# Optimization experiments

Measured on AMD Instinct MI355X. Metric: run time of the kernel, lower is better.

## Reference

```python
import math
import jax, jax.numpy as jnp
from jax import lax

D_MODEL = 1024
BATCH = 8
SEQ = 8192
DEPTH = 2

GRID_W = 64
CTX_LEN = 256
N_MIXERS = 2
N_RWKV = (DEPTH + N_MIXERS - 1) // N_MIXERS
N_MLA = DEPTH // N_MIXERS
NORM_EPS = 1e-6
RWKV_HEAD = 64
RWKV_HEADS = D_MODEL // RWKV_HEAD
DECAY_LORA = 64
ICLR_LORA = 64
GN_EPS = 64e-5
N_DIR = 2
MLA_HEADS = 16
QK_NOPE = 64
QK_ROPE = 32
V_HEAD = 64
Q_LORA = 384
KV_LORA = 256
MLA_GATE = MLA_HEADS * V_HEAD
MLA_IN = Q_LORA + KV_LORA + QK_ROPE + MLA_GATE
ROPE_THETA = 10000.0
Q_BLOCK = 128


def rmsnorm(x, g, eps=NORM_EPS):
    xf = x.astype(jnp.float32)
    y = xf * lax.rsqrt(jnp.mean(xf * xf, axis=-1, keepdims=True) + eps)
    return (y * g.astype(jnp.float32)).astype(x.dtype)


def centred_shift(h):
    prev = jnp.pad(h[:, :-1], ((0, 0), (1, 0), (0, 0)))
    nxt = jnp.pad(h[:, 1:], ((0, 0), (0, 1), (0, 0)))
    return 0.5 * (prev + nxt) - h


def rwkv_prepare(h, mu, w_in, w0, w1, w2, a0, a1, a2, k_k, k_a):
    B, T, D = h.shape
    xx = centred_shift(h)
    lerp = lambda j: h + xx * mu[j]
    heads = lambda t: t.reshape(t.shape[:-1] + (RWKV_HEADS, RWKV_HEAD))
    r = heads(lerp(0) @ w_in[0])
    k = heads(lerp(1) @ w_in[1])
    v = heads(lerp(2) @ w_in[2])
    gate = lerp(3) @ w_in[3]
    xw, xa = lerp(4), lerp(5)
    wpre = w0[:, None, None, :] + jnp.einsum('nbtr,nrd->nbtd', jnp.tanh(jnp.einsum('btd,ndr->nbtr', xw, w1)), w2)
    wpre = wpre.astype(jnp.float32)
    logw = heads(-jnp.exp(-jax.nn.softplus(-wpre) - 0.5))
    a = heads(jax.nn.sigmoid(a0[:, None, None, :] + jnp.einsum('nbtr,nrd->nbtd', jnp.einsum('btd,ndr->nbtr', xa, a1), a2)))
    kkf = (k * k_k.reshape(RWKV_HEADS, RWKV_HEAD)).astype(jnp.float32)
    kk = (kkf / jnp.maximum(jnp.linalg.norm(kkf, axis=-1, keepdims=True), 1e-12)).astype(h.dtype)
    k_dir = k[None] * (1.0 + (a - 1.0) * k_a.reshape(RWKV_HEADS, RWKV_HEAD))
    b = kk[None] * a
    return r, logw, k_dir, v, -kk, b, gate


def orient_shared(t):
    return jnp.stack([t, jnp.flip(t, 1)])


def orient_dir(t):
    return jnp.stack([t[0], jnp.flip(t[1], 1)])


def wkv_scan(r, logw, k, v, a, b, s0):
    tm = lambda t: jnp.moveaxis(t.astype(jnp.float32), 2, 0)

    def step(s, inp):
        r_t, lw_t, k_t, v_t, a_t, b_t = inp
        sa = jnp.einsum('dbhij,dbhj->dbhi', s, a_t)
        s = s * jnp.exp(lw_t)[..., None, :] + sa[..., None] * b_t[..., None, :] + v_t[..., None] * k_t[..., None, :]
        return s, jnp.einsum('dbhij,dbhj->dbhi', s, r_t)

    s_fin, y = lax.scan(step, s0, (tm(r), tm(logw), tm(k), tm(v), tm(a), tm(b)))
    return jnp.moveaxis(y, 0, 2), s_fin


def rwkv_run(prep, s0):
    r, logw, k_dir, v, a_vec, b, gate = prep
    return wkv_scan(orient_shared(r), orient_dir(logw), orient_dir(k_dir), orient_shared(v),
                    orient_shared(a_vec), orient_dir(b), s0)


def rwkv_readout(y, prep, r_k, lnx_g, lnx_b, w_out):
    r, logw, k_dir, v, a_vec, b, gate = prep
    B, T, D = gate.shape
    yf = y[0] + jnp.flip(y[1], 1)
    mean = jnp.mean(yf, axis=-1, keepdims=True)
    var = jnp.mean(jnp.square(yf - mean), axis=-1, keepdims=True)
    yn = ((yf - mean) * lax.rsqrt(var + GN_EPS)).reshape(B, T, D).astype(gate.dtype) * lnx_g + lnx_b
    bonus = jnp.sum(r[None] * k_dir * r_k, axis=(0, -1))[..., None] * v
    o = (yn + bonus.reshape(B, T, D)) * jax.nn.silu(gate)
    return o @ w_out


def rwkv_mixer(h_x, h_c, mu, w_in, w0, w1, w2, a0, a1, a2, k_k, k_a, r_k, lnx_g, lnx_b, w_out, need_ctx):
    B = h_x.shape[0]
    p_c = rwkv_prepare(h_c, mu, w_in, w0, w1, w2, a0, a1, a2, k_k, k_a)
    p_x = rwkv_prepare(h_x, mu, w_in, w0, w1, w2, a0, a1, a2, k_k, k_a)
    s0 = jnp.zeros((N_DIR, B, RWKV_HEADS, RWKV_HEAD, RWKV_HEAD), jnp.float32)
    y_c, s_c = rwkv_run(p_c, s0)
    y_x, _ = rwkv_run(p_x, s_c)
    d_x = rwkv_readout(y_x, p_x, r_k, lnx_g, lnx_b, w_out)
    d_c = rwkv_readout(y_c, p_c, r_k, lnx_g, lnx_b, w_out) if need_ctx else None
    return d_x, d_c


def axial_rope_angles(T, rows):
    row = jnp.broadcast_to(jnp.arange(rows)[:, None], (rows, GRID_W)).reshape(T).astype(jnp.float32)
    col = jnp.broadcast_to(jnp.arange(GRID_W)[None, :], (rows, GRID_W)).reshape(T).astype(jnp.float32)
    n_axis = QK_ROPE // 2
    inv = 1.0 / (ROPE_THETA ** (jnp.arange(0, n_axis, 2, dtype=jnp.float32) / n_axis))
    ang = jnp.concatenate([row[:, None] * inv, col[:, None] * inv], axis=-1)
    return jnp.cos(ang), jnp.sin(ang)


def apply_rope(x, cos, sin):
    half = QK_ROPE // 2
    x1, x2 = x[..., :half], x[..., half:]
    c = cos[:, None, :].astype(x.dtype)
    s = sin[:, None, :].astype(x.dtype)
    return jnp.concatenate([x1 * c - x2 * s, x1 * s + x2 * c], axis=-1)


def mla_project(h, w_in, q_norm_g, w_qb, kv_norm_g, w_kvb, cos=None, sin=None):
    B, T, D = h.shape
    p = h @ w_in
    q_c, kv_c, k_pe, gate = jnp.split(p, [Q_LORA, Q_LORA + KV_LORA, Q_LORA + KV_LORA + QK_ROPE], axis=-1)
    q = (rmsnorm(q_c, q_norm_g) @ w_qb).reshape(B, T, MLA_HEADS, QK_NOPE + QK_ROPE)
    kv = (rmsnorm(kv_c, kv_norm_g) @ w_kvb).reshape(B, T, MLA_HEADS, QK_NOPE + V_HEAD)
    q_nope, q_pe = q[..., :QK_NOPE], q[..., QK_NOPE:]
    k_nope, v = kv[..., :QK_NOPE], kv[..., QK_NOPE:]
    k_pe = k_pe[:, :, None, :]
    if cos is not None:
        q_pe = apply_rope(q_pe, cos, sin)
        k_pe = apply_rope(k_pe, cos, sin)
    q = jnp.concatenate([q_nope, q_pe], axis=-1)
    k = jnp.concatenate([k_nope, jnp.broadcast_to(k_pe, (B, T, MLA_HEADS, QK_ROPE))], axis=-1)
    return q, k, v, gate


def attend(q, k, v):
    s = jnp.einsum('bqhd,bkhd->bhqk', q, k, preferred_element_type=jnp.float32) * (1.0 / math.sqrt(QK_NOPE + QK_ROPE))
    p = jax.nn.softmax(s, axis=-1).astype(v.dtype)
    return jnp.einsum('bhqk,bkhd->bqhd', p, v, preferred_element_type=jnp.float32).astype(q.dtype)


def mla_mixer(h_x, h_c, cos, sin, w_in, q_norm_g, w_qb, kv_norm_g, w_kvb, w_out, need_ctx):
    B, T, D = h_x.shape
    L = h_c.shape[1]
    q_x, k_x, v_x, g_x = mla_project(h_x, w_in, q_norm_g, w_qb, kv_norm_g, w_kvb, cos, sin)
    q_c, k_c, v_c, g_c = mla_project(h_c, w_in, q_norm_g, w_qb, kv_norm_g, w_kvb)
    k_all = jnp.concatenate([k_x, k_c], axis=1)
    v_all = jnp.concatenate([v_x, v_c], axis=1)
    qb = q_x.reshape(B, T // Q_BLOCK, Q_BLOCK, MLA_HEADS, QK_NOPE + QK_ROPE).swapaxes(0, 1)
    o = lax.map(lambda qblk: attend(qblk, k_all, v_all), qb)
    o = o.swapaxes(0, 1).reshape(B, T, MLA_GATE)
    d_x = (o * jax.nn.silu(g_x)) @ w_out
    d_c = None
    if need_ctx:
        o_c = attend(q_c, k_c, v_c).reshape(B, L, MLA_GATE)
        d_c = (o_c * jax.nn.silu(g_c)) @ w_out
    return d_x, d_c


def setup_inputs(seed: int = 0) -> dict:
    key = jax.random.key(seed)
    ks = iter(jax.random.split(key, 40))
    nrm = lambda shape, scale: scale * jax.random.normal(next(ks), shape, jnp.float32)
    D, NR, NM = D_MODEL, N_RWKV, N_MLA
    return {
        'x': nrm((BATCH, SEQ, D), 1.0),
        'c': nrm((BATCH, D), 1.0),
        'ctx': nrm((BATCH, CTX_LEN, D), 1.0),
        'c_ctx': nrm((D,), 1.0),
        'norm_g': 1.0 + nrm((DEPTH, D), 0.05),
        'mod_w': nrm((DEPTH, D, 3 * D), 0.5 * D ** -0.5),
        'mod_b': nrm((DEPTH, 3 * D), 0.05),
        'rwkv_mu': jax.random.uniform(next(ks), (NR, 6, D), jnp.float32),
        'rwkv_w_in': nrm((NR, 4, D, D), D ** -0.5),
        'rwkv_w0': jax.random.uniform(next(ks), (NR, N_DIR, D), jnp.float32, -6.0, -1.0),
        'rwkv_w1': nrm((NR, N_DIR, D, DECAY_LORA), D ** -0.5),
        'rwkv_w2': nrm((NR, N_DIR, DECAY_LORA, D), 0.5 * DECAY_LORA ** -0.5),
        'rwkv_a0': nrm((NR, N_DIR, D), 0.1),
        'rwkv_a1': nrm((NR, N_DIR, D, ICLR_LORA), D ** -0.5),
        'rwkv_a2': nrm((NR, N_DIR, ICLR_LORA, D), 0.5 * ICLR_LORA ** -0.5),
        'rwkv_k_k': 0.85 + nrm((NR, D), 0.05),
        'rwkv_k_a': 1.0 + nrm((NR, D), 0.05),
        'rwkv_r_k': nrm((NR, RWKV_HEADS, RWKV_HEAD), 0.1),
        'rwkv_lnx_g': 1.0 + nrm((NR, D), 0.05),
        'rwkv_lnx_b': nrm((NR, D), 0.02),
        'rwkv_w_out': nrm((NR, D, D), D ** -0.5),
        'mla_w_in': nrm((NM, D, MLA_IN), D ** -0.5),
        'mla_q_norm_g': 1.0 + nrm((NM, Q_LORA), 0.05),
        'mla_w_qb': nrm((NM, Q_LORA, MLA_HEADS * (QK_NOPE + QK_ROPE)), Q_LORA ** -0.5),
        'mla_kv_norm_g': 1.0 + nrm((NM, KV_LORA), 0.05),
        'mla_w_kvb': nrm((NM, KV_LORA, MLA_HEADS * (QK_NOPE + V_HEAD)), KV_LORA ** -0.5),
        'mla_w_out': nrm((NM, MLA_GATE, D), MLA_GATE ** -0.5),
        'final_g': 1.0 + nrm((D,), 0.05),
    }


def reference(x, c, ctx, c_ctx, norm_g, mod_w, mod_b, rwkv_mu, rwkv_w_in, rwkv_w0, rwkv_w1, rwkv_w2,
              rwkv_a0, rwkv_a1, rwkv_a2, rwkv_k_k, rwkv_k_a, rwkv_r_k, rwkv_lnx_g, rwkv_lnx_b, rwkv_w_out,
              mla_w_in, mla_q_norm_g, mla_w_qb, mla_kv_norm_g, mla_w_kvb, mla_w_out, final_g):
    T = x.shape[1]
    ROWS = T // GRID_W
    cos, sin = axial_rope_angles(T, ROWS)
    for i in range(DEPTH):
        last = i == DEPTH - 1
        mod_x = jax.nn.silu(c) @ mod_w[i] + mod_b[i]
        mod_c = jax.nn.silu(c_ctx) @ mod_w[i] + mod_b[i]
        sh_x, sc_x, g_x = jnp.split(mod_x[:, None, :], 3, axis=-1)
        sh_c, sc_c, g_c = jnp.split(mod_c, 3, axis=-1)
        h_x = rmsnorm(x, norm_g[i]) * (1.0 + sc_x) + sh_x
        h_c = rmsnorm(ctx, norm_g[i]) * (1.0 + sc_c) + sh_c
        j = i // N_MIXERS
        if i % N_MIXERS == 0:
            d_x, d_c = rwkv_mixer(h_x, h_c, rwkv_mu[j], rwkv_w_in[j], rwkv_w0[j], rwkv_w1[j], rwkv_w2[j],
                                  rwkv_a0[j], rwkv_a1[j], rwkv_a2[j], rwkv_k_k[j], rwkv_k_a[j], rwkv_r_k[j],
                                  rwkv_lnx_g[j], rwkv_lnx_b[j], rwkv_w_out[j], not last)
        else:
            d_x, d_c = mla_mixer(h_x, h_c, cos, sin, mla_w_in[j], mla_q_norm_g[j], mla_w_qb[j],
                                 mla_kv_norm_g[j], mla_w_kvb[j], mla_w_out[j], not last)
        x = x + g_x * d_x
        if not last:
            ctx = ctx + g_c * d_c
    return rmsnorm(x, final_g)
```

## Files before the change

### kernel.hip

```cpp
#include <hip/hip_runtime.h>
#include <hip/hip_cooperative_groups.h>
#include <cstdio>
#include <cstdint>
namespace cg = cooperative_groups;

typedef unsigned short bf16_t;
typedef short bf16x8 __attribute__((ext_vector_type(8)));
typedef short s16x4 __attribute__((ext_vector_type(4)));
typedef float f32x16 __attribute__((ext_vector_type(16)));
typedef float f32x4 __attribute__((ext_vector_type(4)));
typedef float f32x2 __attribute__((ext_vector_type(2)));
typedef unsigned u32x4 __attribute__((ext_vector_type(4)));
typedef unsigned u32x2 __attribute__((ext_vector_type(2)));

constexpr int D = 1024, NB = 8, T = 8192, L = 256, TL = T + L, NTOK = NB * TL;
constexpr int NTHR = 512;

constexpr size_t U = (size_t)NTOK * 1024 * 2;
constexpr size_t OFF_H = 0, OFF_R = U, OFF_K = 2 * U, OFF_V = 3 * U, OFF_G = 4 * U, OFF_Y0 = 5 * U, OFF_Y1 = 6 * U;
constexpr size_t OFF_LORA = 7 * U;
constexpr size_t OFF_BONUS = OFF_LORA + (size_t)NTOK * 256 * 2;
constexpr size_t OFF_WIN0 = OFF_BONUS + (size_t)2 * NTOK * 16 * 4;
constexpr size_t OFF_WOUT0 = OFF_WIN0 + (size_t)4352 * 1024 * 2;
constexpr size_t OFF_WIN1 = OFF_WOUT0 + (size_t)1024 * 1024 * 2;
constexpr size_t OFF_WQB = OFF_WIN1 + (size_t)1792 * 1024 * 2;
constexpr size_t OFF_WKVB = OFF_WQB + (size_t)1536 * 384 * 2;
constexpr size_t OFF_WOUT1 = OFF_WKVB + (size_t)2048 * 256 * 2;
constexpr size_t OFF_MOD = OFF_WOUT1 + (size_t)1024 * 1024 * 2;
constexpr size_t OFF_ROPE = OFF_MOD + (size_t)2 * 9 * 3072 * 4;
constexpr size_t OFF_CTX1 = OFF_ROPE + (size_t)128 * 8 * 2 * 4;
constexpr size_t WS_END = OFF_CTX1 + (size_t)2048 * 1024 * 4;
constexpr size_t OFF_QC = OFF_V;
constexpr size_t OFF_KVC = OFF_QC + (size_t)NTOK * 384 * 2;
constexpr size_t OFF_KPE = OFF_KVC + (size_t)NTOK * 256 * 2;
constexpr size_t OFF_G1 = OFF_G;
constexpr size_t OFF_Q = OFF_R;
constexpr size_t OFF_KV = OFF_Y0;

struct Params { const float* in[28]; float* out; unsigned char* ws; };

typedef __bf16 bf16x2_t __attribute__((ext_vector_type(2)));
__device__ __forceinline__ unsigned cvtpk(float lo, float hi) { f32x2 v = {lo, hi}; bf16x2_t b = __builtin_convertvector(v, bf16x2_t); return *(unsigned*)&b; }
__device__ __forceinline__ float bf2f(bf16_t u) { return __uint_as_float(((unsigned)u) << 16); }
__device__ __forceinline__ bf16_t f2bf(float f) { return (bf16_t)(cvtpk(f, 0.f) & 0xffffu); }
__device__ __forceinline__ float lo16(unsigned w) { return __uint_as_float(w << 16); }
__device__ __forceinline__ float hi16(unsigned w) { return __uint_as_float(w & 0xffff0000u); }
__device__ __forceinline__ void st_bf16x4(bf16_t* p, float a, float b, float c, float d) { u32x2 w = {cvtpk(a, b), cvtpk(c, d)}; *(u32x2*)p = w; }
__device__ __forceinline__ float wave_sum(float v) {
#pragma unroll
  for (int o = 32; o; o >>= 1) v += __shfl_xor(v, o);
  return v;
}
__device__ __forceinline__ float dpp_f(float v, const int ctrl_sel) {
  int r;
  if (ctrl_sel == 0) r = __builtin_amdgcn_update_dpp(0, __float_as_int(v), 0xB1, 0xF, 0xF, true);
  else if (ctrl_sel == 1) r = __builtin_amdgcn_update_dpp(0, __float_as_int(v), 0x4E, 0xF, 0xF, true);
  else r = __builtin_amdgcn_update_dpp(0, __float_as_int(v), 0x141, 0xF, 0xF, true);
  return __int_as_float(r);
}
__device__ __forceinline__ float red8(float v) { v += dpp_f(v, 0); v += dpp_f(v, 1); v += dpp_f(v, 2); return v; }
__device__ __forceinline__ int crow(int r, int hi) { return (r & 3) + 8 * (r >> 2) + 4 * hi; }
__device__ __forceinline__ float sigmoidf_(float x) { return 1.f / (1.f + __expf(-x)); }
#define MFMA(a, b, c) __builtin_amdgcn_mfma_f32_32x32x16_bf16((a), (b), (c), 0, 0, 0)

constexpr int G_LDT = 144;
constexpr int G_SSQ_OFF = 2 * (256 + 256) * G_LDT;
constexpr int LDS_BYTES = G_SSQ_OFF + 1024;

template <int AMODE, int BN, class Epi>
__device__ __forceinline__ void gemm_tile(const bf16_t* A, const int lda, const bf16_t* Bt, const int K, const int m0, const float* mu, char* lds, const Epi& epi) {
  constexpr int WN = BN / 64, MI = WN, NBR = BN / 64, G_STAGE = (256 + BN) * G_LDT;
  const int tid = threadIdx.x, lane = tid & 63, wid = tid >> 6, r32 = lane & 31, hi = lane >> 5;
  const int wm = wid / WN, wn = wid % WN;
  const int srow = tid >> 3, scc = (tid & 7) * 8;
  f32x16 acc[MI][2];
#pragma unroll
  for (int i = 0; i < MI; ++i)
#pragma unroll
    for (int j = 0; j < 2; ++j)
#pragma unroll
// ... 160 lines not shown
    bf16_t* p;
    if (gc < 384) p = QC + (size_t)row * 384 + gc;
    else if (gc < 640) p = KVC + (size_t)row * 256 + (gc - 384);
    else p = G1 + (size_t)row * 1024 + (gc - 768);
#pragma unroll
    for (int g = 0; g < 4; ++g) st_bf16x4(p + 8 * g, a[4 * g], a[4 * g + 1], a[4 * g + 2], a[4 * g + 3]);
  }
};

constexpr float AT_SCALE = 0.10206207261596575f;
constexpr float AT_THR = 8.f;
__device__ void tr_job(const float* src, int ld, int K, int N, bf16_t* dst, const float* kscale, char* lds, float gscale = 1.f) {
  float* tile = (float*)lds;
  const int tid = threadIdx.x, nK = K >> 6, nN = (N + 63) >> 6;
  for (int tIdx = blockIdx.x; tIdx < nK * nN; tIdx += gridDim.x) {
    const int k0 = (tIdx % nK) * 64, n0 = (tIdx / nK) * 64;
#pragma unroll
    for (int i = 0; i < 8; ++i) {
      const int kk = (tid >> 6) + 8 * i, nn = tid & 63;
      float v = 0.f;
      if (n0 + nn < N) { v = src[(size_t)(k0 + kk) * ld + n0 + nn] * gscale; if (kscale) v *= kscale[k0 + kk]; }
      tile[kk * 65 + nn] = v;
    }
    __syncthreads();
#pragma unroll
    for (int i = 0; i < 8; ++i) {
      const int nn = (tid >> 6) + 8 * i, kk = tid & 63;
      if (n0 + nn < N) dst[(size_t)(n0 + nn) * K + k0 + kk] = f2bf(tile[kk * 65 + nn]);
    }
    __syncthreads();
  }
}

__device__ void phase_prologue(const Params& p, char* lds) {
  unsigned char* ws = p.ws;
  bf16_t* WIN0 = (bf16_t*)(ws + OFF_WIN0);
  for (int j = 0; j < 4; ++j) tr_job(p.in[8] + (size_t)j * 1024 * 1024, 1024, 1024, 1024, WIN0 + (size_t)j * 1024 * 1024, nullptr, lds);
  for (int d = 0; d < 2; ++d) {
    tr_job(p.in[10] + (size_t)d * 1024 * 64, 64, 1024, 64, WIN0 + (size_t)(4096 + d * 64) * 1024, nullptr, lds);
    tr_job(p.in[13] + (size_t)d * 1024 * 64, 64, 1024, 64, WIN0 + (size_t)(4224 + d * 64) * 1024, nullptr, lds);
  }
  tr_job(p.in[20], 1024, 1024, 1024, (bf16_t*)(ws + OFF_WOUT0), nullptr, lds);
  bf16_t* WIN1 = (bf16_t*)(ws + OFF_WIN1);
  tr_job(p.in[21], 1696, 1024, 640, WIN1, nullptr, lds);
  tr_job(p.in[21] + 640, 1696, 1024, 32, WIN1 + (size_t)640 * 1024, nullptr, lds);
  tr_job(p.in[21] + 672, 1696, 1024, 1024, WIN1 + (size_t)768 * 1024, nullptr, lds);
  for (int i = blockIdx.x * NTHR + threadIdx.x; i < 96 * 1024; i += gridDim.x * NTHR) WIN1[(size_t)672 * 1024 + i] = 0;
  tr_job(p.in[23], 1536, 384, 1536, (bf16_t*)(ws + OFF_WQB), p.in[22], lds, AT_SCALE * 1.4426950408889634f);
  tr_job(p.in[25], 2048, 256, 2048, (bf16_t*)(ws + OFF_WKVB), p.in[24], lds);
  tr_job(p.in[26], 1024, 1024, 1024, (bf16_t*)(ws + OFF_WOUT1), nullptr, lds);
  {
    const int i = blockIdx.x * NTHR + threadIdx.x;
    if (i < 1024) {
      const float invf[8] = {1.f, 0.316227766016838f, 0.1f, 0.0316227766016838f, 0.01f, 0.00316227766016838f, 0.001f, 0.000316227766016838f};
      const int pos = i >> 3, m = i & 7;
      float inv = invf[0];
#pragma unroll
      for (int q = 1; q < 8; ++q) inv = (m == q) ? invf[q] : inv;
      const float ang = (float)pos * inv;
      const float kf = rintf(ang * 0.15915494309189535f);
      float r = fmaf(-kf, 6.28125f, ang);
      r = fmaf(-kf, 1.9353071795864769e-3f, r);
      float* rt = (float*)(ws + OFF_ROPE);
      rt[2 * i] = cosf(r); rt[2 * i + 1] = sinf(r);
    }
  }
  {
    float* sil = (float*)lds;
    float* red = sil + 9 * 1024;
    const int tid = threadIdx.x;
    for (int i = tid; i < 9 * 1024; i += NTHR) {
      const int bi = i >> 10, k = i & 1023;
      const float cv = bi < 8 ? p.in[1][bi * 1024 + k] : p.in[3][k];
      sil[i] = cv / (1.f + __expf(-cv));
    }
    __syncthreads();
    float* mod = (float*)(ws + OFF_MOD);
    for (int item = blockIdx.x; item < 192; item += gridDim.x) {
      const int l = item / 96, n0 = (item % 96) * 32, col = tid & 31, kg = tid >> 5;
      float acc[9];
#pragma unroll
      for (int bi = 0; bi < 9; ++bi) acc[bi] = 0.f;
      const float* wp = p.in[5] + ((size_t)l * 1024 + kg * 64) * 3072 + n0 + col;
// ... 98 lines not shown
#pragma unroll
  for (int i = 0; i < 4; ++i) g4[i] = *(const f32x4*)(p.in[4] + i * 256 + lane * 4);
  float mu[4][16];
#pragma unroll
  for (int j = 0; j < 4; ++j)
#pragma unroll
    for (int i = 0; i < 4; ++i) {
      const f32x4 m4 = *(const f32x4*)(p.in[7] + j * 1024 + i * 256 + lane * 4);
      mu[j][4 * i] = m4[0]; mu[j][4 * i + 1] = m4[1]; mu[j][4 * i + 2] = m4[2]; mu[j][4 * i + 3] = m4[3];
    }
  float hp[16], hc[16], hn[16];
  RowX xa, xb, xc;
  if (r0 > 0) { ld_row(p, r0 - 1, lane, xc); }
  ld_row(p, r0, lane, xa);
  if (r0 + 1 < NTOK) ld_row(p, r0 + 1, lane, xb);
  if (r0 > 0) fin_row(mod, g4, lane, xc, hp);
  else {
#pragma unroll
    for (int e = 0; e < 16; ++e) hp[e] = 0.f;
  }
  fin_row(mod, g4, lane, xa, hc);
  xa = xb;
  if (r0 + 2 < NTOK) ld_row(p, r0 + 2, lane, xb);
  for (int n = r0; n < r1; ++n) {
    const int t = n % TL;
    if (n + 3 < NTOK) ld_row(p, n + 3, lane, xc);
    if (n + 1 < NTOK) fin_row(mod, g4, lane, xa, hn);
    else {
#pragma unroll
      for (int e = 0; e < 16; ++e) hn[e] = 0.f;
    }
    const float fp = (t != 0 && t != T) ? 0.5f : 0.f, fn = (t != T - 1 && t != TL - 1) ? 0.5f : 0.f;
#pragma unroll
    for (int i = 0; i < 4; ++i) st_bf16x4(H + (size_t)n * 1024 + i * 256 + lane * 4, hc[4 * i], hc[4 * i + 1], hc[4 * i + 2], hc[4 * i + 3]);
#pragma unroll
    for (int j = 0; j < 4; ++j) {
      bf16_t* dst = lerp_base(p, j, n) + (size_t)n * 1024 + lane * 4;
#pragma unroll
      for (int i = 0; i < 4; ++i) {
        float o[4];
#pragma unroll
        for (int e = 0; e < 4; ++e) { const float c = hc[4 * i + e]; o[e] = c + (fp * hp[4 * i + e] + fn * hn[4 * i + e] - c) * mu[j][4 * i + e]; }
        st_bf16x4(dst + i * 256, o[0], o[1], o[2], o[3]);
      }
    }
#pragma unroll
    for (int e = 0; e < 16; ++e) { hp[e] = hc[e]; hc[e] = hn[e]; }
    xa = xb; xb = xc;
  }
}

__device__ void phase_final(float* out, const float* fg) {
  const int lane = threadIdx.x & 63, gw = blockIdx.x * 8 + (threadIdx.x >> 6), nw = gridDim.x * 8;
  f32x4 g4[4];
#pragma unroll
  for (int i = 0; i < 4; ++i) g4[i] = *(const f32x4*)(fg + i * 256 + lane * 4);
  f32x4 va[4], vb[4];
  if (gw < NB * T) {
#pragma unroll
    for (int i = 0; i < 4; ++i) va[i] = *(const f32x4*)(out + (size_t)gw * D + i * 256 + lane * 4); }
  for (int n = gw; n < NB * T; n += nw) {
    if (n + nw < NB * T) {
#pragma unroll
      for (int i = 0; i < 4; ++i) vb[i] = *(const f32x4*)(out + (size_t)(n + nw) * D + i * 256 + lane * 4); }
    float ss = 0.f;
#pragma unroll
    for (int i = 0; i < 4; ++i) ss += va[i][0] * va[i][0] + va[i][1] * va[i][1] + va[i][2] * va[i][2] + va[i][3] * va[i][3];
    ss = wave_sum(ss);
    const float rstd = rsqrtf(ss * (1.f / 1024.f) + 1e-6f);
#pragma unroll
    for (int i = 0; i < 4; ++i) {
      f32x4 o;
#pragma unroll
      for (int e = 0; e < 4; ++e) o[e] = va[i][e] * rstd * g4[i][e];
      *(f32x4*)(out + (size_t)n * D + i * 256 + lane * 4) = o;
    }
#pragma unroll
    for (int i = 0; i < 4; ++i) va[i] = vb[i];
  }
}

__device__ __forceinline__ int scan_row(int g, int d, int b) {
  if (g < L) { const int tt = d ? (L - 1 - g) : g; return b * TL + T + tt; }
  g -= L; const int tt = d ? (T - 1 - g) : g; return b * TL + tt;
}
constexpr int SC_WD = 0, SC_AR = 8192, SC_BK = SC_AR + 33 * 256, SC_VV = SC_BK + 32768, SC_BUF = SC_VV + 8192;
constexpr int SC_IC = 2 * SC_BUF, SC_YB = SC_IC + 8192, SC_DUMP = SC_YB + 2 * 33 * 256, SC_END = SC_DUMP + 256;
#define MFMA16(a, b, c) __builtin_amdgcn_mfma_f32_16x16x32_bf16((a), (b), (c), 0, 0, 0)
struct ScCoef { u32x4 a0, a1; f32x4 w0, w1, w2, w3; u32x4 k0, k1, k2, k3; float vi; };
__device__ __forceinline__ ScCoef sc_ld(const char* buf, int t, int arOff, int wOff, int bkOff, int vOff) {
  ScCoef c;
  const char* ar = buf + SC_AR + t * 256 + arOff;
  c.a0 = *(const u32x4*)(ar); c.a1 = *(const u32x4*)(ar + 64);
  const char* wd = buf + SC_WD + t * 256 + wOff;
  c.w0 = *(const f32x4*)(wd); c.w1 = *(const f32x4*)(wd + 64); c.w2 = *(const f32x4*)(wd + 128); c.w3 = *(const f32x4*)(wd + 192);
  const char* bk = buf + SC_BK + t * 1024 + bkOff;
  c.k0 = *(const u32x4*)(bk); c.k1 = *(const u32x4*)(bk + 256); c.k2 = *(const u32x4*)(bk + 512); c.k3 = *(const u32x4*)(bk + 768);
  c.vi = *(const float*)(buf + SC_VV + t * 256 + vOff);
  return c;
}
__device__ void phase_scan(const Params& p, char* lds) {
  unsigned char* ws = p.ws;
  const int tid = threadIdx.x, lane = tid & 63, wid = __builtin_amdgcn_readfirstlane(tid >> 6), r32 = lane & 31, hi = lane >> 5;
  const bf16_t* Rg = (const bf16_t*)(ws + OFF_R); const bf16_t* Kg = (const bf16_t*)(ws + OFF_K); const bf16_t* Vg = (const bf16_t*)(ws + OFF_V);
  const bf16_t* Lg = (const bf16_t*)(ws + OFF_LORA);
  constexpr int NCH = TL / 32;
  for (int sidx = blockIdx.x; sidx < 256; sidx += gridDim.x) {
    const int d = sidx >> 7, b = (sidx >> 4) & 7, h = sidx & 15;
    bf16_t* Yg = (bf16_t*)(ws + (d ? OFF_Y1 : OFF_Y0));
    if (wid < 4) {
      const int cw = wid, c16 = lane & 15, q = lane >> 4;
      const int arOff = (c16 & 1) * 128 + q * 16, wOff = q * 16, bkOff = c16 * 16, vOff = (cw * 16 + c16) * 4;
      f32x4 St0 = {0.f, 0.f, 0.f, 0.f}, St1 = St0, St2 = St0, St3 = St0;
      __syncthreads();
      __syncthreads();
      for (int c = 0; c < NCH; ++c) {
        const char* buf = lds + (c & 1) * SC_BUF;
        char* yb = (q == 0) ? (lds + SC_YB + (c & 1) * (33 * 256) + (cw * 16 + c16) * 4) : (lds + SC_DUMP + lane * 4);
        const int ystride = (q == 0) ? 256 : 0;
        ScCoef cur = sc_ld(buf, 0, arOff, wOff, bkOff, vOff);
#pragma unroll 1
        for (int half = 0; half < 2; ++half) {
#pragma unroll 4
          for (int tt = 0; tt < 16; ++tt) {
            const int t = half * 16 + tt;
            const ScCoef nxt = sc_ld(buf, t + 1, arOff, wOff, bkOff, vOff);
            u32x4 b1 = {cvtpk(St0[0], St0[1]), cvtpk(St0[2], St0[3]), cvtpk(St1[0], St1[1]), cvtpk(St1[2], St1[3])};
            u32x4 b2 = {cvtpk(St2[0], St2[1]), cvtpk(St2[2], St2[3]), cvtpk(St3[0], St3[1]), cvtpk(St3[2], St3[3])};
            f32x4 out = {0.f, 0.f, 0.f, 0.f};
            out = MFMA16(*(bf16x8*)&cur.a0, *(bf16x8*)&b1, out);
            out = MFMA16(*(bf16x8*)&cur.a1, *(bf16x8*)&b2, out);
            St0 *= cur.w0; St1 *= cur.w1; St2 *= cur.w2; St3 *= cur.w3;
            u32x4 bu = {q == 0 ? cvtpk(out[0], cur.vi) : 0u, 0u, 0u, 0u};
            St0 = MFMA16(*(bf16x8*)&cur.k0, *(bf16x8*)&bu, St0);
            St1 = MFMA16(*(bf16x8*)&cur.k1, *(bf16x8*)&bu, St1);
            St2 = MFMA16(*(bf16x8*)&cur.k2, *(bf16x8*)&bu, St2);
            St3 = MFMA16(*(bf16x8*)&cur.k3, *(bf16x8*)&bu, St3);
            *(float*)(yb + t * ystride) = out[1];
            cur = nxt;
          }
          if (half == 1) {
            u32x4 b1 = {cvtpk(St0[0], St0[1]), cvtpk(St0[2], St0[3]), cvtpk(St1[0], St1[1]), cvtpk(St1[2], St1[3])};
            u32x4 b2 = {cvtpk(St2[0], St2[1]), cvtpk(St2[2], St2[3]), cvtpk(St3[0], St3[1]), cvtpk(St3[2], St3[3])};
            f32x4 out = {0.f, 0.f, 0.f, 0.f};
            out = MFMA16(*(bf16x8*)&cur.a0, *(bf16x8*)&b1, out);
            out = MFMA16(*(bf16x8*)&cur.a1, *(bf16x8*)&b2, out);
            *(float*)(yb + 32 * ystride) = out[1];
          }
          __syncthreads();
        }
      }
    } else {
      const int pw = wid - 4, ptid = tid - 256;
      const int pstep = ptid >> 3, j0 = (ptid & 7) * 8;
      const int apos0 = (j0 >> 5) * 32 + (((j0 & 31) & 15) >> 2) * 8 + 4 * ((j0 & 31) >> 4), apos1 = apos0 + 8;
      float* Bg = (float*)(ws + OFF_BONUS) + (size_t)d * NTOK * 16;
      float kkc[8], kac[8], rkc[8];
#pragma unroll
      for (int e = 0; e < 8; ++e) { kkc[e] = p.in[15][h * 64 + j0 + e]; kac[e] = p.in[16][h * 64 + j0 + e]; rkc[e] = p.in[17][h * 64 + j0 + e]; }
      const int mat = pw >> 1, jh = pw & 1;
      bf16x8 w2f[4]; float bias;
      {
        const float* W2 = (mat ? p.in[14] : p.in[11]) + (size_t)d * 64 * 1024;
#pragma unroll
        for (int ks = 0; ks < 4; ++ks) {
          u32x4 w;
#pragma unroll
          for (int qq = 0; qq < 4; ++qq) {
            const int r0 = ks * 16 + 8 * hi + 2 * qq;
            w[qq] = cvtpk(W2[(size_t)r0 * 1024 + h * 64 + jh * 32 + r32], W2[(size_t)(r0 + 1) * 1024 + h * 64 + jh * 32 + r32]);
          }
          w2f[ks] = *(bf16x8*)&w;
        }
        bias = (mat ? p.in[12] : p.in[9])[d * 1024 + h * 64 + jh * 32 + r32];
      }
      u32x4 pR, pK, pV; bf16x8 pl[4];
      float kk[8], kr[8], rr[8];
      float* IC = (float*)(lds + SC_IC);
      auto prefetch = [&](int c) {
        const size_t row = (size_t)scan_row(c * 32 + pstep, d, b) * 1024 + h * 64 + j0;
        pR = *(const u32x4*)(Rg + row); pK = *(const u32x4*)(Kg + row); pV = *(const u32x4*)(Vg + row);
        const size_t lrow = (size_t)scan_row(c * 32 + r32, d, b);
#pragma unroll
        for (int ks = 0; ks < 4; ++ks) pl[ks] = *(const bf16x8*)(Lg + lrow * 256 + mat * 128 + d * 64 + ks * 16 + hi * 8);
      };
      auto stageA = [&](int c) {
        char* buf = lds + (c & 1) * SC_BUF;
        float* Wd = (float*)(buf + SC_WD); float* Vv = (float*)(buf + SC_VV); bf16_t* AR = (bf16_t*)(buf + SC_AR);
        f32x16 acc;
#pragma unroll
        for (int r = 0; r < 16; ++r) acc[r] = 0.f;
#pragma unroll
        for (int ks = 0; ks < 4; ++ks) acc = MFMA(pl[ks], w2f[ks], acc);
#pragma unroll
        for (int r = 0; r < 16; ++r) {
          const int step = crow(r, hi), j = jh * 32 + r32;
          const float sg = __builtin_amdgcn_rcpf(1.f + __expf(-(acc[r] + bias)));
          if (mat == 0) Wd[step * 64 + j] = __expf(-0.6065306597126334f * sg); else IC[step * 64 + j] = sg;
        }
        { u32x2 lo = {pR[0], pR[1]}, hi2 = {pR[2], pR[3]};
          *(u32x2*)(AR + (pstep + 1) * 128 + 64 + apos0) = lo; *(u32x2*)(AR + (pstep + 1) * 128 + 64 + apos1) = hi2; }
        float ss = 0.f;
#pragma unroll
        for (int w = 0; w < 4; ++w) {
          rr[2 * w] = lo16(pR[w]); rr[2 * w + 1] = hi16(pR[w]);
          kr[2 * w] = lo16(pK[w]); kr[2 * w + 1] = hi16(pK[w]);
        }
        f32x4 v0 = {lo16(pV[0]), hi16(pV[0]), lo16(pV[1]), hi16(pV[1])}, v1 = {lo16(pV[2]), hi16(pV[2]), lo16(pV[3]), hi16(pV[3])};
        *(f32x4*)(Vv + pstep * 64 + j0) = v0; *(f32x4*)(Vv + pstep * 64 + j0 + 4) = v1;
#pragma unroll
        for (int e = 0; e < 8; ++e) { kk[e] = kr[e] * kkc[e]; ss += kk[e] * kk[e]; }
        ss = red8(ss);
        const float inv = rsqrtf(fmaxf(ss, 1e-24f));
#pragma unroll
        for (int e = 0; e < 8; ++e) kk[e] *= inv;
      };
      auto stageB = [&](int c) {
        char* buf = lds + (c & 1) * SC_BUF;
        u32x4* BK = (u32x4*)(buf + SC_BK); bf16_t* AR = (bf16_t*)(buf + SC_AR);
        const f32x4 i0 = *(const f32x4*)(IC + pstep * 64 + j0), i1 = *(const f32x4*)(IC + pstep * 64 + j0 + 4);
        const float ic[8] = {i0[0], i0[1], i0[2], i0[3], i1[0], i1[1], i1[2], i1[3]};
        { u32x2 lo = {cvtpk(-kk[0], -kk[1]), cvtpk(-kk[2], -kk[3])}, hi2 = {cvtpk(-kk[4], -kk[5]), cvtpk(-kk[6], -kk[7])};
          *(u32x2*)(AR + pstep * 128 + apos0) = lo; *(u32x2*)(AR + pstep * 128 + apos1) = hi2; }
        float bs = 0.f;
#pragma unroll
        for (int e = 0; e < 8; ++e) {
          const float kd = kr[e] * (1.f + (ic[e] - 1.f) * kac[e]);
          u32x4 slot = {cvtpk(kk[e] * ic[e], kd), 0u, 0u, 0u};
          BK[pstep * 64 + j0 + e] = slot;
          bs += rr[e] * kd * rkc[e];
        }
        bs = red8(bs);
        if ((ptid & 7) == 0) Bg[(size_t)scan_row(c * 32 + pstep, d, b) * 16 + h] = bs;
      };
      auto writeout = [&](int c) {
        const float* Yb = (const float*)(lds + SC_YB + (c & 1) * (33 * 256)) + (pstep + 1) * 64 + j0;
        const f32x4 y0 = *(const f32x4*)(Yb), y1 = *(const f32x4*)(Yb + 4);
        u32x4 w = {cvtpk(y0[0], y0[1]), cvtpk(y0[2], y0[3]), cvtpk(y1[0], y1[1]), cvtpk(y1[2], y1[3])};
        *(u32x4*)(Yg + (size_t)scan_row(c * 32 + pstep, d, b) * 1024 + h * 64 + j0) = w;
      };
      prefetch(0);
      stageA(0);
      __syncthreads();
      stageB(0);
      prefetch(1);
      __syncthreads();
      for (int c = 0; c < NCH; ++c) {
        if (c >= 1) writeout(c - 1);
        if (c + 1 < NCH) stageA(c + 1);
        __syncthreads();
        if (c + 1 < NCH) { stageB(c + 1); if (c + 2 < NCH) prefetch(c + 2); }
        __syncthreads();
      }
      writeout(NCH - 1);
    }
    __syncthreads();
  }
}

__device__ void phase_readout(const Params& p) {
  unsigned char* ws = p.ws;
  const bf16_t* Y0 = (const bf16_t*)(ws + OFF_Y0); const bf16_t* Y1 = (const bf16_t*)(ws + OFF_Y1); const bf16_t* Vg = (const bf16_t*)(ws + OFF_V);
  bf16_t* G = (bf16_t*)(ws + OFF_G);
  const float* B0 = (const float*)(ws + OFF_BONUS); const float* B1 = B0 + (size_t)NTOK * 16;
  const int lane = threadIdx.x & 63, gw = blockIdx.x * 8 + (threadIdx.x >> 6), nw = gridDim.x * 8;
  const int c0 = lane * 16, hd = lane >> 2;
  float lg[16], lb[16];
#pragma unroll
  for (int e = 0; e < 16; ++e) { lg[e] = p.in[18][c0 + e]; lb[e] = p.in[19][c0 + e]; }
  for (int n = gw; n < NTOK; n += nw) {
    const size_t o = (size_t)n * 1024 + c0;
    float y[16], v[16], g[16];
#pragma unroll
    for (int q = 0; q < 2; ++q) {
      const u32x4 a = *(const u32x4*)(Y0 + o + 8 * q), bq = *(const u32x4*)(Y1 + o + 8 * q), vv = *(const u32x4*)(Vg + o + 8 * q), gg = *(const u32x4*)(G + o + 8 * q);
#pragma unroll
      for (int w = 0; w < 4; ++w) {
        y[8 * q + 2 * w] = lo16(a[w]) + lo16(bq[w]); y[8 * q + 2 * w + 1] = hi16(a[w]) + hi16(bq[w]);
        v[8 * q + 2 * w] = lo16(vv[w]); v[8 * q + 2 * w + 1] = hi16(vv[w]);
        g[8 * q + 2 * w] = lo16(gg[w]); g[8 * q + 2 * w + 1] = hi16(gg[w]);
      }
    }
    float s = 0.f;
#pragma unroll
    for (int e = 0; e < 16; ++e) s += y[e];
    s += dpp_f(s, 0); s += dpp_f(s, 1);
    const float mean = s * (1.f / 64.f);
    float q2 = 0.f;
#pragma unroll
    for (int e = 0; e < 16; ++e) { const float dlt = y[e] - mean; q2 += dlt * dlt; }
    q2 += dpp_f(q2, 0); q2 += dpp_f(q2, 1);
    const float rs = rsqrtf(q2 * (1.f / 64.f) + 64e-5f);
    const float bonus = B0[(size_t)n * 16 + hd] + B1[(size_t)n * 16 + hd];
    float r[16];
#pragma unroll
    for (int e = 0; e < 16; ++e) {
      const float yn = (y[e] - mean) * rs * lg[e] + lb[e];
      r[e] = (yn + bonus * v[e]) * (g[e] * sigmoidf_(g[e]));
    }
    u32x4 w0 = {cvtpk(r[0], r[1]), cvtpk(r[2], r[3]), cvtpk(r[4], r[5]), cvtpk(r[6], r[7])};
    u32x4 w1 = {cvtpk(r[8], r[9]), cvtpk(r[10], r[11]), cvtpk(r[12], r[13]), cvtpk(r[14], r[15])};
    *(u32x4*)(G + o) = w0; *(u32x4*)(G + o + 8) = w1;
  }
}

constexpr int AT_SHMV = 16384, AT_KROW = 208, AT_SHMK = 64 * AT_KROW;
constexpr int AT_KOFF = 2 * AT_SHMV, AT_WOFF = AT_KOFF + 2 * AT_SHMK;
#define SBAR() __builtin_amdgcn_sched_barrier(0)
__device__ __forceinline__ void at_partialSM(f32x16& p0, f32x16& p1, float& m_reg, float& alpha, bool force) {
  float pm = p0[0];
#pragma unroll
  for (int r = 1; r < 16; ++r) pm = fmaxf(pm, p0[r]);
#pragma unroll
  for (int r = 0; r < 16; ++r) pm = fmaxf(pm, p1[r]);
  { auto rr = __builtin_amdgcn_permlane32_swap(__float_as_uint(pm), __float_as_uint(pm), false, false);
    pm = fmaxf(__uint_as_float(rr[0]), __uint_as_float(rr[1])); }
  if (__builtin_expect(!force && __all(pm <= AT_THR * 1.4426950408889634f), 1)) { alpha = 1.f; }
  else {
    const float dlt = force ? pm : fmaxf(pm, 0.f);
    alpha = force ? 1.f : __builtin_amdgcn_exp2f(-dlt); m_reg += dlt;
#pragma unroll
    for (int r = 0; r < 16; ++r) { p0[r] -= dlt; p1[r] -= dlt; }
  }
#pragma unroll
  for (int r = 0; r < 16; ++r) p0[r] = __builtin_amdgcn_exp2f(p0[r]);
}
__device__ __forceinline__ void at_finishSM(f32x16& p0, f32x16& p1, float alpha, float& l_reg, bf16x8& pa0, bf16x8& pa1, bf16x8& pa2, bf16x8& pa3) {
#pragma unroll
  for (int r = 0; r < 16; ++r) p1[r] = __builtin_amdgcn_exp2f(p1[r]);
  float ps = 0;
#pragma unroll
  for (int r = 0; r < 16; ++r) ps += p0[r];
#pragma unroll
  for (int r = 0; r < 16; ++r) ps += p1[r];
  { auto rr = __builtin_amdgcn_permlane32_swap(__float_as_uint(ps), __float_as_uint(ps), false, false);
// ... 137 lines not shown
        const float gt = bf2f(gin[2 * r + d0]);
        Gw[(size_t)orow * 1024 + d0 * 32] = f2bf(o[d0][r] * rli[r] * gt * sigmoidf_(gt));
      }
    }
    __syncthreads();
#undef SLOAD
#undef SWRITE
#undef SWAIT
#undef RESC
  }
}

struct XcdWalk {
  int start, count, step, idx;
  __device__ __forceinline__ void init(int ntiles) {
    const int x = blockIdx.x & 7, base = ntiles >> 3, rem = ntiles & 7;
    count = base + (x < rem ? 1 : 0); start = x * base + (x < rem ? x : rem); step = gridDim.x >> 3; idx = blockIdx.x >> 3;
  }
  __device__ __forceinline__ bool next(int& o) { if (idx >= count) return false; o = start + idx; idx += step; return true; }
};
__device__ __forceinline__ void tile_mn(int o, int NT, int& mt, int& nt) { const int g = o >> 3; mt = (g / NT) * 8 + (o & 7); nt = g % NT; }

__global__ __launch_bounds__(NTHR, 1) void fwd_megakernel(Params p) {
  extern __shared__ __attribute__((aligned(16))) char lds[];
  cg::grid_group grid = cg::this_grid();
  unsigned char* ws = p.ws;
  bf16_t* H = (bf16_t*)(ws + OFF_H);
  float* mod = (float*)(ws + OFF_MOD);
  float* CTX1 = (float*)(ws + OFF_CTX1);

  phase_prologue(p, lds);
  grid.sync();
  phase_norm_lerp(p, mod);
  grid.sync();
  {
    const bf16_t* WIN0 = (const bf16_t*)(ws + OFF_WIN0);
    const int nbig = 264 * 16;
    XcdWalk wk; wk.init(nbig); int o;
    while (wk.next(o)) {
      EpiBf16 e; e.invK = 0.f;
      {
        int mt, jn; tile_mn(o, 16, mt, jn);
        const int j = jn >> 2, n4 = jn & 3, m0 = mt * 256;
        e.dst = (bf16_t*)(ws + OFF_R + (size_t)j * U); e.ldd = 1024; e.col0 = n4 * 256; e.act = 0; e.m0 = m0;
        gemm_tile<0, 256>(lerp_base(p, j, m0), 1024, WIN0 + (size_t)(j * 1024 + n4 * 256) * 1024, 1024, m0, nullptr, lds, e);
      }
    }
    wk.init(264 * 2);
    while (wk.next(o)) {
      EpiBf16 e; e.invK = 0.f;
      {
        int mt, n2; tile_mn(o, 2, mt, n2);
        const int nt = 32 + n2, m0 = mt * 256;
        e.dst = (bf16_t*)(ws + OFF_LORA); e.ldd = 256; e.col0 = (nt - 32) * 128; e.act = (nt == 32) ? 1 : 0; e.m0 = m0;
        gemm_tile<1, 128>(H, 1024, WIN0 + (size_t)nt * 128 * 1024, 1024, m0, p.in[7] + (nt - 28) * 1024, lds, e);
      }
    }
  }
  grid.sync();
  phase_scan(p, lds);
  grid.sync();
  phase_readout(p);
  grid.sync();
  {
    const bf16_t* A = (const bf16_t*)(ws + OFF_G); const bf16_t* W = (const bf16_t*)(ws + OFF_WOUT0);
    XcdWalk wk; wk.init(264 * 4); int o;
// ... 92 lines not shown
```

Measured before the change: 8.187 ms.

## Chunk-cumulative decay in RWKV scan, overlap weight transposes, prefetch and nontemporal stores

The RWKV chunked scan drops its per-step multiply of the state by the decay. Instead it precomputes cumulative decay products per chunk and folds them into the r, k and a/b operands, scaling the state by the total chunk decay only once at the end. The weight-transpose prologue is split off and run after norm/lerp without a grid sync in between, so the two phases overlap. The groupnorm epilogue now prefetches the next row's inputs, and the norm/lerp outputs use nontemporal stores. Dividing by cumulative decay products (via rcp) risks precision loss or overflow when decays are strong across a chunk.

```diff
diff --git a/kernel.hip b/kernel.hip
--- a/kernel.hip
+++ b/kernel.hip
@@ -46,6 +46,7 @@
 __device__ __forceinline__ float lo16(unsigned w) { return __uint_as_float(w << 16); }
 __device__ __forceinline__ float hi16(unsigned w) { return __uint_as_float(w & 0xffff0000u); }
 __device__ __forceinline__ void st_bf16x4(bf16_t* p, float a, float b, float c, float d) { u32x2 w = {cvtpk(a, b), cvtpk(c, d)}; *(u32x2*)p = w; }
+__device__ __forceinline__ void st_bf16x4_nt(bf16_t* p, float a, float b, float c, float d) { u32x2 w = {cvtpk(a, b), cvtpk(c, d)}; __builtin_nontemporal_store(w, (u32x2*)p); }
 __device__ __forceinline__ float wave_sum(float v) {
 #pragma unroll
   for (int o = 32; o; o >>= 1) v += __shfl_xor(v, o);
@@ -272,7 +273,7 @@
   }
 }
 
-__device__ void phase_prologue(const Params& p, char* lds) {
+__device__ void phase_weights(const Params& p, char* lds) {
   unsigned char* ws = p.ws;
   bf16_t* WIN0 = (bf16_t*)(ws + OFF_WIN0);
   for (int j = 0; j < 4; ++j) tr_job(p.in[8] + (size_t)j * 1024 * 1024, 1024, 1024, 1024, WIN0 + (size_t)j * 1024 * 1024, nullptr, lds);
@@ -289,6 +290,9 @@
   tr_job(p.in[23], 1536, 384, 1536, (bf16_t*)(ws + OFF_WQB), p.in[22], lds, AT_SCALE * 1.4426950408889634f);
   tr_job(p.in[25], 2048, 256, 2048, (bf16_t*)(ws + OFF_WKVB), p.in[24], lds);
   tr_job(p.in[26], 1024, 1024, 1024, (bf16_t*)(ws + OFF_WOUT1), nullptr, lds);
+}
+__device__ void phase_prologue(const Params& p, char* lds) {
+  unsigned char* ws = p.ws;
   {
     const int i = blockIdx.x * NTHR + threadIdx.x;
     if (i < 1024) {
@@ -453,7 +457,7 @@
     }
     const float fp = (t != 0 && t != T) ? 0.5f : 0.f, fn = (t != T - 1 && t != TL - 1) ? 0.5f : 0.f;
 #pragma unroll
-    for (int i = 0; i < 4; ++i) st_bf16x4(H + (size_t)n * 1024 + i * 256 + lane * 4, hc[4 * i], hc[4 * i + 1], hc[4 * i + 2], hc[4 * i + 3]);
+    for (int i = 0; i < 4; ++i) st_bf16x4_nt(H + (size_t)n * 1024 + i * 256 + lane * 4, hc[4 * i], hc[4 * i + 1], hc[4 * i + 2], hc[4 * i + 3]);
 #pragma unroll
     for (int j = 0; j < 4; ++j) {
       bf16_t* dst = lerp_base(p, j, n) + (size_t)n * 1024 + lane * 4;
@@ -462,7 +466,7 @@
         float o[4];
 #pragma unroll
         for (int e = 0; e < 4; ++e) { const float c = hc[4 * i + e]; o[e] = c + (fp * hp[4 * i + e] + fn * hn[4 * i + e] - c) * mu[j][4 * i + e]; }
-        st_bf16x4(dst + i * 256, o[0], o[1], o[2], o[3]);
+        st_bf16x4_nt(dst + i * 256, o[0], o[1], o[2], o[3]);
       }
     }
 #pragma unroll
@@ -508,13 +512,11 @@
 constexpr int SC_WD = 0, SC_AR = 8192, SC_BK = SC_AR + 33 * 256, SC_VV = SC_BK + 32768, SC_BUF = SC_VV + 8192;
 constexpr int SC_IC = 2 * SC_BUF, SC_YB = SC_IC + 8192, SC_DUMP = SC_YB + 2 * 33 * 256, SC_END = SC_DUMP + 256;
 #define MFMA16(a, b, c) __builtin_amdgcn_mfma_f32_16x16x32_bf16((a), (b), (c), 0, 0, 0)
-struct ScCoef { u32x4 a0, a1; f32x4 w0, w1, w2, w3; u32x4 k0, k1, k2, k3; float vi; };
+struct ScCoef { u32x4 a0, a1; u32x4 k0, k1, k2, k3; float vi; };
 __device__ __forceinline__ ScCoef sc_ld(const char* buf, int t, int arOff, int wOff, int bkOff, int vOff) {
   ScCoef c;
   const char* ar = buf + SC_AR + t * 256 + arOff;
   c.a0 = *(const u32x4*)(ar); c.a1 = *(const u32x4*)(ar + 64);
-  const char* wd = buf + SC_WD + t * 256 + wOff;
-  c.w0 = *(const f32x4*)(wd); c.w1 = *(const f32x4*)(wd + 64); c.w2 = *(const f32x4*)(wd + 128); c.w3 = *(const f32x4*)(wd + 192);
   const char* bk = buf + SC_BK + t * 1024 + bkOff;
   c.k0 = *(const u32x4*)(bk); c.k1 = *(const u32x4*)(bk + 256); c.k2 = *(const u32x4*)(bk + 512); c.k3 = *(const u32x4*)(bk + 768);
   c.vi = *(const float*)(buf + SC_VV + t * 256 + vOff);
@@ -551,7 +553,6 @@
             f32x4 out = {0.f, 0.f, 0.f, 0.f};
             out = MFMA16(*(bf16x8*)&cur.a0, *(bf16x8*)&b1, out);
             out = MFMA16(*(bf16x8*)&cur.a1, *(bf16x8*)&b2, out);
-            St0 *= cur.w0; St1 *= cur.w1; St2 *= cur.w2; St3 *= cur.w3;
             u32x4 bu = {q == 0 ? cvtpk(out[0], cur.vi) : 0u, 0u, 0u, 0u};
             St0 = MFMA16(*(bf16x8*)&cur.k0, *(bf16x8*)&bu, St0);
             St1 = MFMA16(*(bf16x8*)&cur.k1, *(bf16x8*)&bu, St1);
@@ -567,6 +568,8 @@
             out = MFMA16(*(bf16x8*)&cur.a0, *(bf16x8*)&b1, out);
             out = MFMA16(*(bf16x8*)&cur.a1, *(bf16x8*)&b2, out);
             *(float*)(yb + 32 * ystride) = out[1];
+            const char* pw = buf + SC_WD + 31 * 256 + wOff;
+            St0 *= *(const f32x4*)(pw); St1 *= *(const f32x4*)(pw + 64); St2 *= *(const f32x4*)(pw + 128); St3 *= *(const f32x4*)(pw + 192);
           }
           __syncthreads();
         }
@@ -613,14 +616,27 @@
         for (int r = 0; r < 16; ++r) acc[r] = 0.f;
 #pragma unroll
         for (int ks = 0; ks < 4; ++ks) acc = MFMA(pl[ks], w2f[ks], acc);
-#pragma unroll
-        for (int r = 0; r < 16; ++r) {
-          const int step = crow(r, hi), j = jh * 32 + r32;
-          const float sg = __builtin_amdgcn_rcpf(1.f + __expf(-(acc[r] + bias)));
-          if (mat == 0) Wd[step * 64 + j] = __expf(-0.6065306597126334f * sg); else IC[step * 64 + j] = sg;
+        if (mat == 0) {
+          float c[16];
+#pragma unroll
+          for (int r = 0; r < 16; ++r) c[r] = -0.6065306597126334f * __builtin_amdgcn_rcpf(1.f + __expf(-(acc[r] + bias)));
+#pragma unroll
+          for (int g = 0; g < 4; ++g) { c[4 * g + 1] += c[4 * g]; c[4 * g + 2] += c[4 * g + 1]; c[4 * g + 3] += c[4 * g + 2]; }
+          float run = 0.f;
+#pragma unroll
+          for (int g = 0; g < 4; ++g) {
+            const float own = c[4 * g + 3];
+            auto rr2 = __builtin_amdgcn_permlane32_swap(__float_as_uint(own), __float_as_uint(own), false, false);
+            const float both = __uint_as_float(rr2[0]) + __uint_as_float(rr2[1]), partner = both - own;
+            const float off = hi ? run + partner : run;
+#pragma unroll
+            for (int e = 0; e < 4; ++e) Wd[crow(4 * g + e, hi) * 64 + jh * 32 + r32] = __expf(off + c[4 * g + e]);
+            run += both;
+          }
+        } else {
+#pragma unroll
+          for (int r = 0; r < 16; ++r) IC[crow(r, hi) * 64 + jh * 32 + r32] = __builtin_amdgcn_rcpf(1.f + __expf(-(acc[r] + bias)));
         }
-        { u32x2 lo = {pR[0], pR[1]}, hi2 = {pR[2], pR[3]};
-          *(u32x2*)(AR + (pstep + 1) * 128 + 64 + apos0) = lo; *(u32x2*)(AR + (pstep + 1) * 128 + 64 + apos1) = hi2; }
         float ss = 0.f;
 #pragma unroll
         for (int w = 0; w < 4; ++w) {
@@ -641,13 +657,22 @@
         u32x4* BK = (u32x4*)(buf + SC_BK); bf16_t* AR = (bf16_t*)(buf + SC_AR);
         const f32x4 i0 = *(const f32x4*)(IC + pstep * 64 + j0), i1 = *(const f32x4*)(IC + pstep * 64 + j0 + 4);
         const float ic[8] = {i0[0], i0[1], i0[2], i0[3], i1[0], i1[1], i1[2], i1[3]};
-        { u32x2 lo = {cvtpk(-kk[0], -kk[1]), cvtpk(-kk[2], -kk[3])}, hi2 = {cvtpk(-kk[4], -kk[5]), cvtpk(-kk[6], -kk[7])};
+        const float* Pt = (const float*)(buf + SC_WD) + pstep * 64 + j0;
+        const f32x4 pt0 = *(const f32x4*)(Pt), pt1 = *(const f32x4*)(Pt + 4);
+        f32x4 pm0 = {1.f, 1.f, 1.f, 1.f}, pm1 = pm0;
+        if (pstep > 0) { pm0 = *(const f32x4*)(Pt - 64); pm1 = *(const f32x4*)(Pt - 60); }
+        const float pt[8] = {pt0[0], pt0[1], pt0[2], pt0[3], pt1[0], pt1[1], pt1[2], pt1[3]};
+        const float pm[8] = {pm0[0], pm0[1], pm0[2], pm0[3], pm1[0], pm1[1], pm1[2], pm1[3]};
+        { u32x2 lo = {cvtpk(-kk[0] * pm[0], -kk[1] * pm[1]), cvtpk(-kk[2] * pm[2], -kk[3] * pm[3])}, hi2 = {cvtpk(-kk[4] * pm[4], -kk[5] * pm[5]), cvtpk(-kk[6] * pm[6], -kk[7] * pm[7])};
           *(u32x2*)(AR + pstep * 128 + apos0) = lo; *(u32x2*)(AR + pstep * 128 + apos1) = hi2; }
+        { u32x2 lo = {cvtpk(rr[0] * pt[0], rr[1] * pt[1]), cvtpk(rr[2] * pt[2], rr[3] * pt[3])}, hi2 = {cvtpk(rr[4] * pt[4], rr[5] * pt[5]), cvtpk(rr[6] * pt[6], rr[7] * pt[7])};
+          *(u32x2*)(AR + (pstep + 1) * 128 + 64 + apos0) = lo; *(u32x2*)(AR + (pstep + 1) * 128 + 64 + apos1) = hi2; }
         float bs = 0.f;
 #pragma unroll
         for (int e = 0; e < 8; ++e) {
           const float kd = kr[e] * (1.f + (ic[e] - 1.f) * kac[e]);
-          u32x4 slot = {cvtpk(kk[e] * ic[e], kd), 0u, 0u, 0u};
+          const float ip = __builtin_amdgcn_rcpf(pt[e]);
+          u32x4 slot = {cvtpk(kk[e] * ic[e] * ip, kd * ip), 0u, 0u, 0u};
           BK[pstep * 64 + j0 + e] = slot;
           bs += rr[e] * kd * rkc[e];
         }
@@ -689,17 +714,26 @@
   float lg[16], lb[16];
 #pragma unroll
   for (int e = 0; e < 16; ++e) { lg[e] = p.in[18][c0 + e]; lb[e] = p.in[19][c0 + e]; }
+  struct RowIn { u32x4 a[2], b[2], v[2], g[2]; float b0, b1; };
+  auto ldr = [&](int n, RowIn& r) {
+    const size_t o = (size_t)n * 1024 + c0;
+#pragma unroll
+    for (int q = 0; q < 2; ++q) { r.a[q] = *(const u32x4*)(Y0 + o + 8 * q); r.b[q] = *(const u32x4*)(Y1 + o + 8 * q); r.v[q] = *(const u32x4*)(Vg + o + 8 * q); r.g[q] = *(const u32x4*)(G + o + 8 * q); }
+    r.b0 = B0[(size_t)n * 16 + hd]; r.b1 = B1[(size_t)n * 16 + hd];
+  };
+  RowIn cur, nxt;
+  if (gw < NTOK) ldr(gw, cur);
   for (int n = gw; n < NTOK; n += nw) {
+    if (n + nw < NTOK) ldr(n + nw, nxt);
     const size_t o = (size_t)n * 1024 + c0;
     float y[16], v[16], g[16];
 #pragma unroll
     for (int q = 0; q < 2; ++q) {
-      const u32x4 a = *(const u32x4*)(Y0 + o + 8 * q), bq = *(const u32x4*)(Y1 + o + 8 * q), vv = *(const u32x4*)(Vg + o + 8 * q), gg = *(const u32x4*)(G + o + 8 * q);
 #pragma unroll
       for (int w = 0; w < 4; ++w) {
-        y[8 * q + 2 * w] = lo16(a[w]) + lo16(bq[w]); y[8 * q + 2 * w + 1] = hi16(a[w]) + hi16(bq[w]);
-        v[8 * q + 2 * w] = lo16(vv[w]); v[8 * q + 2 * w + 1] = hi16(vv[w]);
-        g[8 * q + 2 * w] = lo16(gg[w]); g[8 * q + 2 * w + 1] = hi16(gg[w]);
+        y[8 * q + 2 * w] = lo16(cur.a[q][w]) + lo16(cur.b[q][w]); y[8 * q + 2 * w + 1] = hi16(cur.a[q][w]) + hi16(cur.b[q][w]);
+        v[8 * q + 2 * w] = lo16(cur.v[q][w]); v[8 * q + 2 * w + 1] = hi16(cur.v[q][w]);
+        g[8 * q + 2 * w] = lo16(cur.g[q][w]); g[8 * q + 2 * w + 1] = hi16(cur.g[q][w]);
       }
     }
     float s = 0.f;
@@ -712,7 +746,7 @@
     for (int e = 0; e < 16; ++e) { const float dlt = y[e] - mean; q2 += dlt * dlt; }
     q2 += dpp_f(q2, 0); q2 += dpp_f(q2, 1);
     const float rs = rsqrtf(q2 * (1.f / 64.f) + 64e-5f);
-    const float bonus = B0[(size_t)n * 16 + hd] + B1[(size_t)n * 16 + hd];
+    const float bonus = cur.b0 + cur.b1;
     float r[16];
 #pragma unroll
     for (int e = 0; e < 16; ++e) {
@@ -722,6 +756,7 @@
     u32x4 w0 = {cvtpk(r[0], r[1]), cvtpk(r[2], r[3]), cvtpk(r[4], r[5]), cvtpk(r[6], r[7])};
     u32x4 w1 = {cvtpk(r[8], r[9]), cvtpk(r[10], r[11]), cvtpk(r[12], r[13]), cvtpk(r[14], r[15])};
     *(u32x4*)(G + o) = w0; *(u32x4*)(G + o + 8) = w1;
+    cur = nxt;
   }
 }
 
@@ -925,6 +960,7 @@
   phase_prologue(p, lds);
   grid.sync();
   phase_norm_lerp(p, mod);
+  phase_weights(p, lds);
   grid.sync();
   {
     const bf16_t* WIN0 = (const bf16_t*)(ws + OFF_WIN0);
```

New measurement: 7.806 ms. 4.6% less time.
